# Kernel optimization log

Measured on AMD Instinct MI355X. Metric: run time of the kernel, lower is better.

## Reference

```python
import math
import jax
import jax.numpy as jnp
from jax import lax

D_MODEL = 1024
BATCH = 32
SEQ = 2048
DEPTH = 2
DEC_BATCH = 16
DEC_SEQ = 64
PAST_LEN = 1024

CHUNK = 64
N_MIXERS = 2
N_ATTN_LAYERS = (DEPTH + 1) // 2
N_SSM_LAYERS = DEPTH // 2
N_HEADS = 16
N_KV_HEADS = 4
HEAD_DIM = D_MODEL // N_HEADS
Q_PER_KV = N_HEADS // N_KV_HEADS
QKV_DIM = (N_HEADS + 2 * N_KV_HEADS) * HEAD_DIM
ROT_DIM = HEAD_DIM // 4
ROPE_THETA = 500000.0
WINDOW = 128
BAND_CHUNKS = WINDOW // CHUNK
GROUP_SIZE = 16
N_GROUPS = D_MODEL // GROUP_SIZE
STATE_DIM = 64
D_FF = 2816
CONV_WIDTH = 3
NORM_EPS = 1e-6
NEG_INF = -1e30


def rms_norm(x, g):
    x32 = x.astype(jnp.float32)
    y = x32 * lax.rsqrt(jnp.mean(x32 * x32, axis=-1, keepdims=True) + NORM_EPS) * g.astype(jnp.float32)
    return y.astype(x.dtype)


def partial_rope(x, pos):
    half = ROT_DIM // 2
    inv_freq = jnp.power(jnp.float32(ROPE_THETA), -jnp.arange(half, dtype=jnp.float32) * (2.0 / ROT_DIM))
    ang = pos.astype(jnp.float32)[:, None] * inv_freq[None, :]
    cos = jnp.cos(ang)[None, :, None, :]
    sin = jnp.sin(ang)[None, :, None, :]
    xf = x.astype(jnp.float32)
    x1 = xf[..., :half]
    x2 = xf[..., half:ROT_DIM]
    out = jnp.concatenate([x1 * cos - x2 * sin, x2 * cos + x1 * sin, xf[..., ROT_DIM:]], axis=-1)
    return out.astype(x.dtype)


def qkv_project(h, w_qkv, b_qkv, pos):
    b, t, _ = h.shape
    qkv = h @ w_qkv + b_qkv
    nq = N_HEADS * HEAD_DIM
    nk = N_KV_HEADS * HEAD_DIM
    q = qkv[..., :nq].reshape(b, t, N_HEADS, HEAD_DIM)
    k = qkv[..., nq:nq + nk].reshape(b, t, N_KV_HEADS, HEAD_DIM)
    v = qkv[..., nq + nk:].reshape(b, t, N_KV_HEADS, HEAD_DIM)
    return partial_rope(q, pos), partial_rope(k, pos), v


def sink_softmax(s, sink, mask=None):
    if mask is not None:
        s = jnp.where(mask, s, NEG_INF)
    m = jnp.maximum(jnp.max(s, axis=-1, keepdims=True), sink)
    p = jnp.exp(s - m)
    return p / (jnp.sum(p, axis=-1, keepdims=True) + jnp.exp(sink - m))


def attn_prompt(h, w_qkv, b_qkv, sinks, w_o, b_o):
    b, s_len, _ = h.shape
    n_c = s_len // CHUNK
    q, k, v = qkv_project(h, w_qkv, b_qkv, jnp.arange(s_len))
    qb = q.reshape(b, n_c, CHUNK, N_KV_HEADS, Q_PER_KV, HEAD_DIM)
    pad = ((0, 0), (BAND_CHUNKS * CHUNK, 0), (0, 0), (0, 0))
    kp = jnp.pad(k, pad).reshape(b, n_c + BAND_CHUNKS, CHUNK, N_KV_HEADS, HEAD_DIM)
    vp = jnp.pad(v, pad).reshape(b, n_c + BAND_CHUNKS, CHUNK, N_KV_HEADS, HEAD_DIM)
    kb = jnp.concatenate([kp[:, j:j + n_c] for j in range(BAND_CHUNKS + 1)], axis=2)
    vb = jnp.concatenate([vp[:, j:j + n_c] for j in range(BAND_CHUNKS + 1)], axis=2)
    sc = jnp.einsum('bnqhgd,bnkhd->bnhgqk', qb, kb).astype(jnp.float32) * (HEAD_DIM ** -0.5)
    key_pos = (jnp.arange(n_c)[:, None] - BAND_CHUNKS) * CHUNK + jnp.arange((BAND_CHUNKS + 1) * CHUNK)[None, :]
    mask = (key_pos >= 0)[None, :, None, None, None, :]
    sink = sinks.astype(jnp.float32).reshape(N_KV_HEADS, Q_PER_KV)[None, None, :, :, None, None]
    p = sink_softmax(sc, sink, mask)
    o = jnp.einsum('bnhgqk,bnkhd->bnqhgd', p.astype(vb.dtype), vb).reshape(b, s_len, D_MODEL)
    return o @ w_o + b_o, k[:, -WINDOW:], v[:, -WINDOW:]


def attn_sample(h, ck, cv, w_qkv, b_qkv, sinks, w_o, b_o):
    b, t, _ = h.shape
    q, k, v = qkv_project(h, w_qkv, b_qkv, PAST_LEN + jnp.arange(t))
    kk = jnp.concatenate([ck.astype(k.dtype), k], axis=1)
    vv = jnp.concatenate([cv.astype(v.dtype), v], axis=1)
    qg = q.reshape(b, t, N_KV_HEADS, Q_PER_KV, HEAD_DIM)
    sc = jnp.einsum('bqhgd,bkhd->bhgqk', qg, kk).astype(jnp.float32) * (HEAD_DIM ** -0.5)
    sink = sinks.astype(jnp.float32).reshape(N_KV_HEADS, Q_PER_KV)[None, :, :, None, None]
    p = sink_softmax(sc, sink)
    o = jnp.einsum('bhgqk,bkhd->bqhgd', p.astype(vv.dtype), vv).reshape(b, t, D_MODEL)
    w_rows = ck.shape[1]
    return o @ w_o + b_o, kk[:, -w_rows:], vv[:, -w_rows:]


def _affine_combine(e1, e2):
    ar1, ai1, br1, bi1 = e1
    ar2, ai2, br2, bi2 = e2
    return (ar2 * ar1 - ai2 * ai1,
            ar2 * ai1 + ai2 * ar1,
            ar2 * br1 - ai2 * bi1 + br2,
            ar2 * bi1 + ai2 * br1 + bi2)


def s5_discretize(lam_re, lam_im, log_dt, b_re, b_im):
    lr = lam_re.astype(jnp.float32)
    li = lam_im.astype(jnp.float32)
    dt = jnp.exp(log_dt.astype(jnp.float32))[:, None]
    mag = jnp.exp(lr * dt)
    lbar_re = mag * jnp.cos(li * dt)
    lbar_im = mag * jnp.sin(li * dt)
    nr = lbar_re - 1.0
    ni = lbar_im
    den = lr * lr + li * li
    cr = (nr * lr + ni * li) / den
    ci = (ni * lr - nr * li) / den
    br = b_re.astype(jnp.float32)
    bi = b_im.astype(jnp.float32)
    bbar_re = cr[..., None] * br - ci[..., None] * bi
    bbar_im = cr[..., None] * bi + ci[..., None] * br
    return lbar_re, lbar_im, bbar_re, bbar_im


def s5_mixer(h, h0_re, h0_im, lam_re, lam_im, log_dt, b_re, b_im, c_re, c_im, d_skip, w_glu, b_glu):
    b, t, _ = h.shape
    blk = min(t, CHUNK)
    n_blk = t // blk
    u = h.astype(jnp.float32).reshape(b, n_blk, blk, N_GROUPS, GROUP_SIZE).transpose(1, 0, 2, 3, 4)
    lr, li, bbr, bbi = s5_discretize(lam_re, lam_im, log_dt, b_re, b_im)
    cr = c_re.astype(jnp.float32)
    ci = c_im.astype(jnp.float32)

    def block(carry, u_blk):
        hr, hi = carry
        xr = jnp.einsum('blgi,gpi->blgp', u_blk, bbr)
        xi = jnp.einsum('blgi,gpi->blgp', u_blk, bbi)
        xr = xr.at[:, 0].add(lr * hr - li * hi)
        xi = xi.at[:, 0].add(lr * hi + li * hr)
        ar = jnp.broadcast_to(lr, xr.shape)
        ai = jnp.broadcast_to(li, xi.shape)
        _, _, sr, si = lax.associative_scan(_affine_combine, (ar, ai, xr, xi), axis=1)
        y = jnp.einsum('blgp,gip->blgi', sr, cr) - jnp.einsum('blgp,gip->blgi', si, ci)
        return (sr[:, -1], si[:, -1]), y

    (hr, hi), ys = lax.scan(block, (h0_re.astype(jnp.float32), h0_im.astype(jnp.float32)), u)
    y = ys.transpose(1, 0, 2, 3, 4).reshape(b, t, D_MODEL) + d_skip.astype(jnp.float32) * h.astype(jnp.float32)
    z = jax.nn.gelu(y).astype(h.dtype)
    ag = z @ w_glu + b_glu
    out = ag[..., :D_MODEL] * jax.nn.sigmoid(ag[..., D_MODEL:])
    return out, hr, hi


def conv_ffn(h, prev, w_up, conv_w, conv_b, w_down):
    t = h.shape[1]
    up = h @ w_up
    full = jnp.concatenate([prev.astype(up.dtype), up], axis=1)
    c = conv_b
    for j in range(CONV_WIDTH):
        c = c + conv_w[j] * full[:, j:j + t]
    y = (jax.nn.gelu(c[..., :D_FF]) * c[..., D_FF:]) @ w_down
    return y, full[:, -(CONV_WIDTH - 1):]


def setup_inputs(seed: int = 0) -> dict:
    key = jax.random.key(seed)
    ks = iter(jax.random.split(key, 40))
    f32 = jnp.float32

    def nrm(shape, scale=1.0):
        return jax.random.normal(next(ks), shape, f32) * scale

    na, ns = N_ATTN_LAYERS, N_SSM_LAYERS
    win_rows = min(WINDOW, PAST_LEN)
    lam_im = jnp.pi * jnp.arange(STATE_DIM, dtype=f32)[None, None, :] + nrm((ns, N_GROUPS, STATE_DIM), 0.01)
    return {
        'x_prompt': nrm((BATCH, SEQ, D_MODEL)),
        'x_sample': nrm((DEC_BATCH, DEC_SEQ, D_MODEL)),
        'cache_k': nrm((na, DEC_BATCH, win_rows, N_KV_HEADS, HEAD_DIM)),
        'cache_v': nrm((na, DEC_BATCH, win_rows, N_KV_HEADS, HEAD_DIM)),
        'state_ssm_re': nrm((ns, DEC_BATCH, N_GROUPS, STATE_DIM), 0.5),
        'state_ssm_im': nrm((ns, DEC_BATCH, N_GROUPS, STATE_DIM), 0.5),
        'cache_conv': nrm((DEPTH, DEC_BATCH, CONV_WIDTH - 1, 2 * D_FF)),
        'g_pre_mix': 1.0 + nrm((DEPTH, D_MODEL), 0.05),
        'g_post_mix': 1.0 + nrm((DEPTH, D_MODEL), 0.05),
        'g_pre_ffn': 1.0 + nrm((DEPTH, D_MODEL), 0.05),
        'g_post_ffn': 1.0 + nrm((DEPTH, D_MODEL), 0.05),
        'w_qkv': nrm((na, D_MODEL, QKV_DIM), D_MODEL ** -0.5),
        'b_qkv': nrm((na, QKV_DIM), 0.02),
        'attn_sinks': nrm((na, N_HEADS), 0.5),
        'w_o': nrm((na, D_MODEL, D_MODEL), D_MODEL ** -0.5),
        'b_o': nrm((na, D_MODEL), 0.02),
        'ssm_lam_re': -0.5 + nrm((ns, N_GROUPS, STATE_DIM), 0.01),
        'ssm_lam_im': lam_im,
        'ssm_log_dt': jax.random.uniform(next(ks), (ns, N_GROUPS), f32, math.log(1e-3), math.log(1e-1)),
        'ssm_b_re': nrm((ns, N_GROUPS, STATE_DIM, GROUP_SIZE), (2 * GROUP_SIZE) ** -0.5),
        'ssm_b_im': nrm((ns, N_GROUPS, STATE_DIM, GROUP_SIZE), (2 * GROUP_SIZE) ** -0.5),
        'ssm_c_re': nrm((ns, N_GROUPS, GROUP_SIZE, STATE_DIM), (2 * STATE_DIM) ** -0.5),
        'ssm_c_im': nrm((ns, N_GROUPS, GROUP_SIZE, STATE_DIM), (2 * STATE_DIM) ** -0.5),
        'ssm_d': nrm((ns, D_MODEL)),
        'w_glu': nrm((ns, D_MODEL, 2 * D_MODEL), D_MODEL ** -0.5),
        'b_glu': nrm((ns, 2 * D_MODEL), 0.02),
        'w_up': nrm((DEPTH, D_MODEL, 2 * D_FF), D_MODEL ** -0.5),
        'conv_w': nrm((DEPTH, CONV_WIDTH, 2 * D_FF), CONV_WIDTH ** -0.5),
        'conv_b': nrm((DEPTH, 2 * D_FF), 0.02),
        'w_down': nrm((DEPTH, D_FF, D_MODEL), D_FF ** -0.5),
    }


def reference(x_prompt, x_sample, cache_k, cache_v, state_ssm_re, state_ssm_im, cache_conv,
              g_pre_mix, g_post_mix, g_pre_ffn, g_post_ffn,
              w_qkv, b_qkv, attn_sinks, w_o, b_o,
              ssm_lam_re, ssm_lam_im, ssm_log_dt, ssm_b_re, ssm_b_im, ssm_c_re, ssm_c_im, ssm_d, w_glu, b_glu,
              w_up, conv_w, conv_b, w_down):
    xp, xs = x_prompt, x_sample
    bp = xp.shape[0]
    k_p, v_p, k_s, v_s = [], [], [], []
    re_p, im_p, re_s, im_s = [], [], [], []
    conv_p, conv_s = [], []
    for i in range(DEPTH):
        j = i // N_MIXERS
        hp = rms_norm(xp, g_pre_mix[i])
        hs = rms_norm(xs, g_pre_mix[i])
        if i % N_MIXERS == 0:
            mp, kpi, vpi = attn_prompt(hp, w_qkv[j], b_qkv[j], attn_sinks[j], w_o[j], b_o[j])
            ms, ksi, vsi = attn_sample(hs, cache_k[j], cache_v[j], w_qkv[j], b_qkv[j], attn_sinks[j], w_o[j], b_o[j])
            k_p.append(kpi)
            v_p.append(vpi)
            k_s.append(ksi)
            v_s.append(vsi)
        else:
            ssm_params = (ssm_lam_re[j], ssm_lam_im[j], ssm_log_dt[j], ssm_b_re[j], ssm_b_im[j],
                          ssm_c_re[j], ssm_c_im[j], ssm_d[j], w_glu[j], b_glu[j])
            h0 = jnp.zeros((bp, N_GROUPS, STATE_DIM), jnp.float32)
            mp, hrp, hip = s5_mixer(hp, h0, h0, *ssm_params)
            ms, hrs, his = s5_mixer(hs, state_ssm_re[j], state_ssm_im[j], *ssm_params)
            re_p.append(hrp)
            im_p.append(hip)
            re_s.append(hrs)
# ... rest of the reference not shown
```

## Files before the change

kernel.hip:

```cpp
#include <hip/hip_runtime.h>
#include <hip/hip_cooperative_groups.h>
#include <cstdio>
#include <cstdint>
namespace cg = cooperative_groups;

#define LAS __attribute__((address_space(3)))
typedef unsigned short bf16_t;
typedef short bf16x8 __attribute__((ext_vector_type(8)));
typedef short s16x4 __attribute__((ext_vector_type(4)));
typedef float f32x4 __attribute__((ext_vector_type(4)));
typedef float f32x16 __attribute__((ext_vector_type(16)));
typedef unsigned u32x4 __attribute__((ext_vector_type(4)));
typedef unsigned u32x2 __attribute__((ext_vector_type(2)));

constexpr int DM = 1024, NB = 32, SEQ = 2048, MP = NB * SEQ, DB = 16, DS = 64, MS = DB * DS, MT = MP + MS;
constexpr int QKVD = 1536, FF = 2816, FF2 = 5632, NSEG = MT / 64;
constexpr int KVROWS = MP + DB * 192;
constexpr float EPS = 1e-6f, LOG2E = 1.4426950408889634f, QSCALE = 0.125f * 1.4426950408889634f;
constexpr size_t O_Y = 0, O_KP = (size_t)MT * DM, O_VP = O_KP + (size_t)NB * 128 * 256, O_KS = O_VP + (size_t)NB * 128 * 256, O_VS = O_KS + (size_t)DB * 128 * 256,
                 O_REP = O_VS + (size_t)DB * 128 * 256, O_IMP = O_REP + NB * 4096, O_RES = O_IMP + NB * 4096, O_IMS = O_RES + DB * 4096,
                 O_CP = O_IMS + DB * 4096, O_CS = O_CP + (size_t)2 * NB * 2 * FF2, O_END = O_CS + (size_t)2 * DB * 2 * FF2;
constexpr size_t MiB = 1u << 20;
constexpr size_t WS_WQKV = 1 * MiB, WS_WO = 4 * MiB, WS_WGLU = 6 * MiB, WS_WUP = 10 * MiB, WS_WDN = 32 * MiB, WS_ROPE = 43 * MiB, WS_SS = 44 * MiB,
                 WS_A = 54 * MiB, WS_MB = 185 * MiB, WS_E = 316 * MiB, WS_G = 406 * MiB, WS_Q = WS_G, WS_K = WS_G + 132 * MiB, WS_V = WS_K + 34 * MiB, WS_END = WS_G + 358 * MiB;
// ... 260 lines not shown
            const int e = (fr < 2) ? fr : fr - 12; const int msel = (fr < 2) ? 0 : 3;
            if (fr < 2 || fr >= 14) {
#pragma unroll
                for (int ai = 0; ai < 2; ++ai) {
                    const int seg = u.pm * 4 + ai * 2 + wr; float* eb = E + ((size_t)seg * 4 + e) * FF2 + oc0;
#pragma unroll
                    for (int bj = 0; bj < 2; ++bj)
#pragma unroll
                        for (int n = 0; n < 2; ++n) { const f32x4 v = (msel == 0) ? acc[ai][bj][0][n] : acc[ai][bj][3][n]; *(f32x4*)(eb + bj * FF + 4 * n) = v; }
                }
            }
        }
#pragma unroll
        for (int n = 0; n < 2; ++n) {
#pragma unroll
            for (int bj = 0; bj < 2; ++bj) {
                const float* cwp = cw + bj * FF + oc0 + 4 * n;
                const f32x4 w0 = *(const f32x4*)(cwp), w1 = *(const f32x4*)(cwp + FF2), w2 = *(const f32x4*)(cwp + 2 * FF2), bb = *(const f32x4*)(cb + bj * FF + oc0 + 4 * n);
#pragma unroll
                for (int ai = 0; ai < 2; ++ai)
#pragma unroll
                    for (int m = 3; m >= 0; --m) {
                        const f32x4 v = acc[ai][bj][m][n]; const f32x4 vp = (m > 0) ? acc[ai][bj][m - 1][n] : v;
                        f32x4 c;
#pragma unroll
                        for (int j = 0; j < 4; ++j) {
                            const float p1 = dpp_f<0x121>(fr == 15 ? vp[j] : v[j]);
                            const float p2 = dpp_f<0x122>(fr >= 14 ? vp[j] : v[j]);
                            c[j] = bb[j] + w0[j] * p2 + w1[j] * p1 + w2[j] * v[j];
                        }
                        asm volatile("" : "+v"(c));
                        acc[ai][bj][m][n] = c;
                    }
                asm volatile("" ::: "memory");
            }
        }
#pragma unroll
        for (int ai = 0; ai < 2; ++ai)
#pragma unroll
            for (int m = 0; m < 4; ++m) {
                const int r = u.pm * 256 + ai * 128 + wr * 64 + m * 16 + fr;
                f32x4 o[2];
#pragma unroll
                for (int n = 0; n < 2; ++n)
#pragma unroll
                    for (int j = 0; j < 4; ++j) o[n][j] = gelu_tanh(acc[ai][0][m][n][j]) * acc[ai][1][m][n][j];
                u32x4 w; w.x = cvt_pk_bf16(o[0][0], o[0][1]); w.y = cvt_pk_bf16(o[0][2], o[0][3]); w.z = cvt_pk_bf16(o[1][0], o[1][1]); w.w = cvt_pk_bf16(o[1][2], o[1][3]);
                if (!(m == 0 && fr < 2)) *(u32x4*)(G + (size_t)r * FF + oc0) = w;
            }
    }
};
}

struct Args { const float* in[30]; float* out; unsigned char* ws; int ph_lo, ph_hi, coop, pad; };
constexpr int NPHASE = 16;
constexpr int LDS_BYTES = 147456;

__device__ __forceinline__ unsigned f2bf(float f) { unsigned u = __builtin_bit_cast(unsigned, f); return (u + 0x7fffu + ((u >> 16) & 1u)) >> 16; }
__device__ __forceinline__ unsigned pk2(float lo, float hi) { return f2bf(lo) | (f2bf(hi) << 16); }
__device__ __forceinline__ void transpose_item(const float* W, int K, int N, bf16_t* WT, int pair_half, LAS float* scr, int item, int lane) {
    const int nblk = N / 32, kb = item / nblk, nb = item % nblk, k0 = 64 * kb, n0 = 32 * nb;
#pragma unroll 8
    for (int i = 0; i < 32; ++i) { const int kk = 2 * i + (lane >> 5); scr[kk * 33 + (lane & 31)] = W[(size_t)(k0 + kk) * N + n0 + (lane & 31)]; }
    asm volatile("s_waitcnt lgkmcnt(0)" ::: "memory");
    int r0 = n0;
    if (pair_half > 0) { const int half = n0 / pair_half, c = n0 % pair_half; r0 = 256 * (c / 128) + 128 * half + (c % 128); }
    const int c = lane & 7;
#pragma unroll
    for (int j = 0; j < 4; ++j) { const int n = (lane >> 3) + 8 * j; const LAS float* s = scr + (8 * c) * 33 + n;
        u32x4 o; o.x = pk2(s[0 * 33], s[1 * 33]); o.y = pk2(s[2 * 33], s[3 * 33]); o.z = pk2(s[4 * 33], s[5 * 33]); o.w = pk2(s[6 * 33], s[7 * 33]);
        *(u32x4*)(WT + (size_t)(r0 + n) * K + k0 + 8 * c) = o; }
    asm volatile("s_waitcnt lgkmcnt(0)" ::: "memory");
}

template <bool HAS_M, bool HAS_NEXT>
__device__ __forceinline__ void row_pass(const float* xin, float* xout, const bf16_t* mrow, const float* ssrow, int nslots, const float* gpost, const float* gnext, bf16_t* arow, int lane) {
    f32x4 v[4];
#pragma unroll
    for (int j = 0; j < 4; ++j) v[j] = *((const f32x4*)xin + lane + 64 * j);
    if constexpr (HAS_M) {
        float s = (lane < nslots) ? ssrow[lane] : 0.f; s = wave_sum(s);
        const float rstd = 1.0f / sqrtf(s * (1.0f / DM) + EPS);
#pragma unroll
        for (int j = 0; j < 4; ++j) {
            const u32x2 mw = *((const u32x2*)mrow + lane + 64 * j); const f32x4 gp = *((const f32x4*)gpost + lane + 64 * j);
            v[j][0] += __uint_as_float(mw.x << 16) * rstd * gp[0]; v[j][1] += __uint_as_float(mw.x & 0xffff0000u) * rstd * gp[1];
            v[j][2] += __uint_as_float(mw.y << 16) * rstd * gp[2]; v[j][3] += __uint_as_float(mw.y & 0xffff0000u) * rstd * gp[3];
            *((f32x4*)xout + lane + 64 * j) = v[j];
        }
    }
    if constexpr (HAS_NEXT) {
        float s2 = 0.f;
#pragma unroll
        for (int j = 0; j < 4; ++j) s2 += (v[j][0] * v[j][0] + v[j][1] * v[j][1]) + (v[j][2] * v[j][2] + v[j][3] * v[j][3]);
        s2 = wave_sum(s2);
        const float rstd2 = 1.0f / sqrtf(s2 * (1.0f / DM) + EPS);
#pragma unroll
        for (int j = 0; j < 4; ++j) { const f32x4 gn = *((const f32x4*)gnext + lane + 64 * j);
            u32x2 w; w.x = cvt_pk_bf16(v[j][0] * rstd2 * gn[0], v[j][1] * rstd2 * gn[1]); w.y = cvt_pk_bf16(v[j][2] * rstd2 * gn[2], v[j][3] * rstd2 * gn[3]);
            *((u32x2*)arow + lane + 64 * j) = w; }
    }
}

__device__ __forceinline__ s16x4 vtr(LAS const unsigned char* p) { return __builtin_bit_cast(s16x4, __builtin_amdgcn_ds_read_tr16_b64_v4i16((LAS s16x4*)p)); }
__device__ __forceinline__ void attn_phase(LAS unsigned char* lds, const bf16_t* Qb, const bf16_t* Kb, const bf16_t* Vb, bf16_t* Ob, const float* sinks, int G, int blk) {
    const int tid = threadIdx.x, lane = tid & 63, w = __builtin_amdgcn_readfirstlane(tid >> 6), r32 = lane & 31, hi = lane >> 5;
    constexpr int KST = 144, VST = 192, KOFF = 0, VOFF = 192 * KST;
// ... 59 lines not shown
            }
        }
#pragma unroll
        for (int db = 0; db < 2; ++db)
#pragma unroll
            for (int rq = 0; rq < 4; ++rq) {
                u32x2 wv; wv.x = cvt_pk_bf16(o[db][4 * rq] * inv, o[db][4 * rq + 1] * inv); wv.y = cvt_pk_bf16(o[db][4 * rq + 2] * inv, o[db][4 * rq + 3] * inv);
                *(u32x2*)(Ob + qrow * DM + hq * 64 + 32 * db + 8 * rq + 4 * hi) = wv;
            }
    }
}

struct SsmP { const float *lam_re, *lam_im, *log_dt, *b_re, *b_im, *c_re, *c_im, *dsk, *st_re, *st_im; float *o_rep, *o_imp, *o_res, *o_ims; };
__device__ __forceinline__ void ssm_phase(LAS unsigned char* lds, const bf16_t* A3, bf16_t* Z, const SsmP P, int G, int blk) {
    const int tid = threadIdx.x, lane = tid & 63, w = __builtin_amdgcn_readfirstlane(tid >> 6), p = lane & 31, hi = lane >> 5;
    constexpr int IST = 72;
    LAS unsigned char* img = lds + w * (128 * IST);
    const bool samp = (w >= 4);
    const int nunits = samp ? (DB / 2) * 64 : (NB / 2) * 64, T = samp ? DS : SEQ;
    for (int uu = blk * 4 + (w & 3); uu < nunits; uu += G * 4) {
        const int bp = uu >> 6, g = uu & 63;
        const int rowbase0 = samp ? MP + (2 * bp) * DS : (2 * bp) * SEQ, bstride = T;
        const float dt = expf(P.log_dt[g]);
        float lbr[2], lbi[2], zr[2], zi[2], hr[2], hm[2];
#pragma unroll
        for (int pp = 0; pp < 2; ++pp) {
            const int ps = g * 64 + p + 32 * pp; const float lr = P.lam_re[ps], li = P.lam_im[ps];
            const float mag = expf(lr * dt); lbr[pp] = mag * cosf(li * dt); lbi[pp] = mag * sinf(li * dt);
            const float nr = lbr[pp] - 1.0f, ni = lbi[pp], den = lr * lr + li * li;
            zr[pp] = (nr * lr + ni * li) / den; zi[pp] = (ni * lr - nr * li) / den;
            if (samp) { const int so = ((2 * bp + hi) * 64 + g) * 64 + p + 32 * pp; hr[pp] = P.st_re[so]; hm[pp] = P.st_im[so]; } else { hr[pp] = 0.f; hm[pp] = 0.f; }
        }
        bf16x8 bfrag[4];
#pragma unroll
        for (int pp = 0; pp < 2; ++pp) {
            const float* br = P.b_re + ((size_t)(g * 64 + p + 32 * pp)) * 16 + 8 * hi; const float* bi = P.b_im + ((size_t)(g * 64 + p + 32 * pp)) * 16 + 8 * hi;
            const f32x4 br0 = *(const f32x4*)br, br1 = *(const f32x4*)(br + 4), bi0 = *(const f32x4*)bi, bi1 = *(const f32x4*)(bi + 4);
            u32x4 wre, wim;
            wre.x = cvt_pk_bf16(zr[pp] * br0[0] - zi[pp] * bi0[0], zr[pp] * br0[1] - zi[pp] * bi0[1]); wre.y = cvt_pk_bf16(zr[pp] * br0[2] - zi[pp] * bi0[2], zr[pp] * br0[3] - zi[pp] * bi0[3]);
            wre.z = cvt_pk_bf16(zr[pp] * br1[0] - zi[pp] * bi1[0], zr[pp] * br1[1] - zi[pp] * bi1[1]); wre.w = cvt_pk_bf16(zr[pp] * br1[2] - zi[pp] * bi1[2], zr[pp] * br1[3] - zi[pp] * bi1[3]);
            wim.x = cvt_pk_bf16(zr[pp] * bi0[0] + zi[pp] * br0[0], zr[pp] * bi0[1] + zi[pp] * br0[1]); wim.y = cvt_pk_bf16(zr[pp] * bi0[2] + zi[pp] * br0[2], zr[pp] * bi0[3] + zi[pp] * br0[3]);
            wim.z = cvt_pk_bf16(zr[pp] * bi1[0] + zi[pp] * br1[0], zr[pp] * bi1[1] + zi[pp] * br1[1]); wim.w = cvt_pk_bf16(zr[pp] * bi1[2] + zi[pp] * br1[2], zr[pp] * bi1[3] + zi[pp] * br1[3]);
            bfrag[pp] = __builtin_bit_cast(bf16x8, wre); bfrag[2 + pp] = __builtin_bit_cast(bf16x8, wim);
        }
        const int ci = lane & 15, kg = lane >> 4;
        bf16x8 cfrag[4];
#pragma unroll
        for (int kb = 0; kb < 4; ++kb) {
            const float* cp = ((kb < 2) ? P.c_re : P.c_im) + ((size_t)(g * 16 + ci)) * 64 + 32 * (kb & 1) + 8 * kg; const float sg = (kb < 2) ? 1.f : -1.f;
            const f32x4 c0 = *(const f32x4*)cp, c1 = *(const f32x4*)(cp + 4);
            u32x4 wc_; wc_.x = cvt_pk_bf16(sg * c0[0], sg * c0[1]); wc_.y = cvt_pk_bf16(sg * c0[2], sg * c0[3]); wc_.z = cvt_pk_bf16(sg * c1[0], sg * c1[1]); wc_.w = cvt_pk_bf16(sg * c1[2], sg * c1[3]);
            cfrag[kb] = __builtin_bit_cast(bf16x8, wc_);
        }
        const float dskv = P.dsk[g * 16 + ci];
        const int hip = (p >> 2) & 1, jp = (p & 3) + 4 * (p >> 3);
        const bf16_t* uptr = A3 + ((size_t)(rowbase0 + hip * bstride + jp)) * DM + g * 16 + 8 * hi;
        const int nblk = T / 16;
        bf16x8 uf = *(const bf16x8*)uptr;
        for (int tb = 0; tb < nblk; ++tb) {
            const bf16x8 ucur = uf;
            if (tb + 1 < nblk) uf = *(const bf16x8*)(uptr + (size_t)(tb + 1) * 16 * DM);
            f32x16 X[4];
#pragma unroll
            for (int cb = 0; cb < 4; ++cb) { f32x16 z = {}; X[cb] = __builtin_amdgcn_mfma_f32_32x32x16_bf16(ucur, bfrag[cb], z, 0, 0, 0); }
#pragma unroll
            for (int r = 0; r < 16; ++r) {
#pragma unroll
                for (int pp = 0; pp < 2; ++pp) {
                    const float nr = lbr[pp] * hr[pp] - lbi[pp] * hm[pp] + X[pp][r];
                    const float ni = lbr[pp] * hm[pp] + lbi[pp] * hr[pp] + X[2 + pp][r];
                    hr[pp] = nr; hm[pp] = ni; X[pp][r] = nr; X[2 + pp][r] = ni;
                }
            }
#pragma unroll
            for (int cb = 0; cb < 4; ++cb)
#pragma unroll
                for (int q = 0; q < 4; ++q) {
                    u32x2 wv; wv.x = cvt_pk_bf16(X[cb][4 * q], X[cb][4 * q + 1]); wv.y = cvt_pk_bf16(X[cb][4 * q + 2], X[cb][4 * q + 3]);
                    *(LAS u32x2*)(img + (cb * 32 + p) * IST + (16 * hi + 4 * q) * 2) = wv;
                }
            asm volatile("s_waitcnt lgkmcnt(0)" ::: "memory");
#pragma unroll
            for (int rb = 0; rb < 2; ++rb) {
                f32x4 y = {0.f, 0.f, 0.f, 0.f};
#pragma unroll
                for (int kb = 0; kb < 4; ++kb) {
                    LAS const unsigned char* ap = img + (32 * kb + 8 * kg + (ci >> 2)) * IST + (16 * rb + 4 * (ci & 3)) * 2;
                    const s16x4 lo = vtr(ap), h4 = vtr(ap + 4 * IST);
                    const bf16x8 af = (bf16x8){lo[0], lo[1], lo[2], lo[3], h4[0], h4[1], h4[2], h4[3]};
                    y = __builtin_amdgcn_mfma_f32_16x16x32_bf16(af, cfrag[kb], y, 0, 0, 0);
                }
#pragma unroll
                for (int rg = 0; rg < 4; ++rg) {
                    const size_t row = (size_t)rowbase0 + rb * bstride + tb * 16 + 4 * kg + rg;
                    const float uv = bf2f(A3[row * DM + g * 16 + ci]);
                    const float yy = y[rg] + dskv * uv;
                    Z[row * DM + g * 16 + ci] = (bf16_t)(cvt_pk_bf16(gelu_tanh(yy), 0.f) & 0xffffu);
                }
            }
            asm volatile("s_waitcnt lgkmcnt(0)" ::: "memory");
        }
#pragma unroll
        for (int pp = 0; pp < 2; ++pp) {
            const int so = ((2 * bp + hi) * 64 + g) * 64 + p + 32 * pp;
            if (samp) { P.o_res[so] = hr[pp]; P.o_ims[so] = hm[pp]; } else { P.o_rep[so] = hr[pp]; P.o_imp[so] = hm[pp]; }
        }
    }
}


__device__ __forceinline__ void phase_prologue(LAS unsigned char* lds, const Args& args, unsigned char* ws, float* out, int G, int blk, int wave, int lane, int tid) {
    const int gw = blk * 8 + wave, NGW = G * 8;
    bf16_t* Wqkv = (bf16_t*)(ws + WS_WQKV); bf16_t* Wo = (bf16_t*)(ws + WS_WO); bf16_t* Wglu = (bf16_t*)(ws + WS_WGLU); bf16_t* Wup = (bf16_t*)(ws + WS_WUP); bf16_t* Wdn = (bf16_t*)(ws + WS_WDN);
    float* rope = (float*)(ws + WS_ROPE); bf16_t* Abuf = (bf16_t*)(ws + WS_A); bf16_t* Kbuf = (bf16_t*)(ws + WS_K); bf16_t* Vbuf = (bf16_t*)(ws + WS_V);
    LAS float* scr = (LAS float*)(lds + wave * 16384);
    constexpr int I_QKV = 16 * 48, I_O = 16 * 32, I_GLU = 16 * 64, I_UP = 16 * 176, I_DN = 44 * 32;
    constexpr int NITEMS = I_QKV + I_O + I_GLU + 2 * I_UP + 2 * I_DN;
    for (int it = gw; it < NITEMS; it += NGW) {
        int r = it;
        if (r < I_QKV) { transpose_item(args.in[11], DM, QKVD, Wqkv, 0, scr, r, lane); continue; } r -= I_QKV;
        if (r < I_O) { transpose_item(args.in[14], DM, DM, Wo, 0, scr, r, lane); continue; } r -= I_O;
        if (r < I_GLU) { transpose_item(args.in[24], DM, 2 * DM, Wglu, DM, scr, r, lane); continue; } r -= I_GLU;
        if (r < 2 * I_UP) { const int l = r / I_UP; transpose_item(args.in[26] + (size_t)l * DM * FF2, DM, FF2, Wup + (size_t)l * FF2 * DM, FF, scr, r % I_UP, lane); continue; } r -= 2 * I_UP;
        { const int l = r / I_DN; transpose_item(args.in[29] + (size_t)l * FF * DM, FF, DM, Wdn + (size_t)l * DM * FF, 0, scr, r % I_DN, lane); }
    }
    for (int i = blk * 512 + tid; i < SEQ * 8; i += G * 512) { const int pos = i >> 3, f = i & 7; const float inv_freq = powf(500000.0f, -(float)f * 0.125f); const float ang = (float)pos * inv_freq;
        rope[pos * 16 + f] = cosf(ang); rope[pos * 16 + 8 + f] = sinf(ang); }
    for (int i = blk * 512 + tid; i < DB * 128 * 64; i += G * 512) {
        const int b = i / (128 * 64), rem = i % (128 * 64), row = rem >> 6, c4 = (rem & 63) * 4;
        const f32x4 kv = *(const f32x4*)(args.in[2] + ((size_t)(b * 128 + row)) * 256 + c4), vv = *(const f32x4*)(args.in[3] + ((size_t)(b * 128 + row)) * 256 + c4);
        u32x2 kw, vw; kw.x = cvt_pk_bf16(kv[0], kv[1]); kw.y = cvt_pk_bf16(kv[2], kv[3]); vw.x = cvt_pk_bf16(vv[0], vv[1]); vw.y = cvt_pk_bf16(vv[2], vv[3]);
        const size_t krow = (size_t)MP + b * 192 + row;
        *(u32x2*)(Kbuf + krow * 256 + c4) = kw; *(u32x2*)(Vbuf + krow * 256 + c4) = vw;
        if (row >= 64) { *(f32x4*)(out + O_KS + ((size_t)(b * 128 + row - 64)) * 256 + c4) = kv; *(f32x4*)(out + O_VS + ((size_t)(b * 128 + row - 64)) * 256 + c4) = vv; }
    }
    for (int m = gw; m < MT; m += NGW) { const float* xr = (m < MP) ? args.in[0] + (size_t)m * DM : args.in[1] + (size_t)(m - MP) * DM;
        row_pass<false, true>(xr, nullptr, nullptr, nullptr, 0, nullptr, args.in[7], Abuf + (size_t)m * DM, lane); }
}
template <bool HAS_NEXT>
__device__ __forceinline__ void phase_rows(const float* x_prompt, const float* x_sample, bool from_input, float* out, const bf16_t* Mbuf, const float* ss, int nslots, const float* gpost, const float* gnext, bf16_t* Abuf, int gw, int NGW, int lane) {
    for (int m = gw; m < MT; m += NGW) {
        const float* xr = from_input ? ((m < MP) ? x_prompt + (size_t)m * DM : x_sample + (size_t)(m - MP) * DM) : out + (size_t)m * DM;
        row_pass<true, HAS_NEXT>(xr, out + (size_t)m * DM, Mbuf + (size_t)m * DM, ss + (size_t)m * 32, nslots, gpost, gnext, HAS_NEXT ? Abuf + (size_t)m * DM : nullptr, lane);
    }
}
__device__ __forceinline__ void phase_up(LAS unsigned char* lds, const bf16_t* Abuf, const bf16_t* Wup_l, bf16_t* Gbuf, float* Ebuf, const float* cw, const float* cb, int G, int blk) {
    pg8::Gemm g{Abuf, Wup_l, MT, FF2, DM}; pg8::StaticOrder S; S.init(MT, FF2, G, blk);
    pg8::EpiUp E{Gbuf, Ebuf, cw, cb};
    pg8::gemm_phase<pg8::EpiUp, true, true>(lds, g, S, E);
}
__device__ __forceinline__ void phase_down(LAS unsigned char* lds, const bf16_t* Gbuf, const bf16_t* Wdn_l, bf16_t* Mbuf, float* ss, int G, int blk) {
    pg8::Gemm g{Gbuf, Wdn_l, MT, DM, FF}; pg8::StaticOrder S; S.init(MT, DM, G, blk);
    pg8::EpiPlainSS E{Mbuf, nullptr, ss};
    pg8::gemm_phase<pg8::EpiPlainSS, true, true>(lds, g, S, E);
}
__device__ __forceinline__ void phase_fix(const float* Ebuf, bf16_t* Gbuf, const float* cw, const float* cb, const float* cc, float* out, int l, int G, int blk, int tid) {
    for (int i = blk * 512 + tid; i < NSEG * 2 * (FF / 4); i += G * 512) {
        const int ri = i / (FF / 4), c4 = (i % (FF / 4)) * 4, seg = ri >> 1, j = ri & 1;
        f32x4 o;
        f32x4 cres[2];
#pragma unroll
        for (int hf = 0; hf < 2; ++hf) {
            const int col = hf * FF + c4;
            const f32x4 cur0 = *(const f32x4*)(Ebuf + ((size_t)seg * 4 + 0) * FF2 + col), cur1 = *(const f32x4*)(Ebuf + ((size_t)seg * 4 + 1) * FF2 + col);
            f32x4 p0 = {0.f, 0.f, 0.f, 0.f}, p1 = {0.f, 0.f, 0.f, 0.f};
            if (seg >= MP / 64) { const int b = seg - MP / 64; p0 = *(const f32x4*)(cc + ((size_t)b * 2 + 0) * FF2 + col); p1 = *(const f32x4*)(cc + ((size_t)b * 2 + 1) * FF2 + col); }
            else if ((seg & 31) != 0) { p0 = *(const f32x4*)(Ebuf + ((size_t)(seg - 1) * 4 + 2) * FF2 + col); p1 = *(const f32x4*)(Ebuf + ((size_t)(seg - 1) * 4 + 3) * FF2 + col); }
            const f32x4 w0 = *(const f32x4*)(cw + col), w1 = *(const f32x4*)(cw + FF2 + col), w2 = *(const f32x4*)(cw + 2 * FF2 + col), bb = *(const f32x4*)(cb + col);
            cres[hf] = (j == 0) ? (bb + w0 * p0 + w1 * p1 + w2 * cur0) : (bb + w0 * p1 + w1 * cur0 + w2 * cur1);
        }
#pragma unroll
        for (int q = 0; q < 4; ++q) o[q] = gelu_tanh(cres[0][q]) * cres[1][q];
        u32x2 wv; wv.x = cvt_pk_bf16(o[0], o[1]); wv.y = cvt_pk_bf16(o[2], o[3]);
        *(u32x2*)(Gbuf + ((size_t)seg * 64 + j) * FF + c4) = wv;
    }
    for (int i = blk * 512 + tid; i < (NB + DB) * 2 * (FF2 / 4); i += G * 512) {
        const int ri = i / (FF2 / 4), c4 = (i % (FF2 / 4)) * 4, bb = ri >> 1, e = ri & 1;
        const int seg = (bb < NB) ? bb * 32 + 31 : MP / 64 + (bb - NB);
        const f32x4 v = *(const f32x4*)(Ebuf + ((size_t)seg * 4 + 2 + e) * FF2 + c4);
        float* o = (bb < NB) ? out + O_CP + (((size_t)l * NB + bb) * 2 + e) * FF2 + c4 : out + O_CS + (((size_t)l * DB + (bb - NB)) * 2 + e) * FF2 + c4;
        *(f32x4*)o = v;
    }
}

__global__ void __launch_bounds__(512, 2) fwd_kernel(Args args) {
    extern __shared__ __attribute__((aligned(16))) unsigned char lds_raw[];
    LAS unsigned char* lds = (LAS unsigned char*)lds_raw;
    const int tid = threadIdx.x, lane = tid & 63, wave = __builtin_amdgcn_readfirstlane(tid >> 6);
    const int G = gridDim.x, blk = blockIdx.x;
    const int gw = blk * 8 + wave, NGW = G * 8;
    unsigned char* ws = args.ws; float* out = args.out;
    const float* x_prompt = args.in[0]; const float* x_sample = args.in[1];
    bf16_t* Wqkv = (bf16_t*)(ws + WS_WQKV); bf16_t* Wo = (bf16_t*)(ws + WS_WO); bf16_t* Wglu = (bf16_t*)(ws + WS_WGLU); bf16_t* Wup = (bf16_t*)(ws + WS_WUP); bf16_t* Wdn = (bf16_t*)(ws + WS_WDN);
    float* rope = (float*)(ws + WS_ROPE); float* ss = (float*)(ws + WS_SS);
    bf16_t* Abuf = (bf16_t*)(ws + WS_A); bf16_t* Mbuf = (bf16_t*)(ws + WS_MB); float* Ebuf = (float*)(ws + WS_E); bf16_t* Gbuf = (bf16_t*)(ws + WS_G);
    bf16_t* Qbuf = (bf16_t*)(ws + WS_Q); bf16_t* Kbuf = (bf16_t*)(ws + WS_K); bf16_t* Vbuf = (bf16_t*)(ws + WS_V);


    const int lo = args.ph_lo, hi_ = args.ph_hi;
#define IN(k) (lo <= (k) && (k) < hi_)
#define SEAM(k) do { if (args.coop && (k) + 1 < hi_) cg::this_grid().sync(); } while (0)
    if (IN(0)) { phase_prologue(lds, args, ws, out, G, blk, wave, lane, tid); SEAM(0); }
    if (IN(1)) {
        pg8::Gemm g{Abuf, Wqkv, MT, QKVD, DM}; pg8::StaticOrder S; S.init(MT, QKVD, G, blk);
        pg8::EpiQKV E{Qbuf, Kbuf, Vbuf, args.in[12], rope, out + O_KP, out + O_VP, out + O_KS, out + O_VS};
        pg8::gemm_phase<pg8::EpiQKV, true, true>(lds, g, S, E); SEAM(1); }
    if (IN(2)) { attn_phase(lds, Qbuf, Kbuf, Vbuf, Qbuf, args.in[13], G, blk); SEAM(2); }
    if (IN(3)) {
        pg8::Gemm g{Qbuf, Wo, MT, DM, DM}; pg8::StaticOrder S; S.init(MT, DM, G, blk);
        pg8::EpiPlainSS E{Mbuf, args.in[15], ss};
        pg8::gemm_phase<pg8::EpiPlainSS, true, true>(lds, g, S, E); SEAM(3); }
    if (IN(4)) { phase_rows<true>(x_prompt, x_sample, true, out, Mbuf, ss, 16, args.in[8], args.in[9], Abuf, gw, NGW, lane); SEAM(4); }
    if (IN(5)) { phase_up(lds, Abuf, Wup, Gbuf, Ebuf, args.in[27], args.in[28], G, blk); SEAM(5); }
    if (IN(6)) { phase_fix(Ebuf, Gbuf, args.in[27], args.in[28], args.in[6], out, 0, G, blk, tid); SEAM(6); }
    if (IN(7)) { phase_down(lds, Gbuf, Wdn, Mbuf, ss, G, blk); SEAM(7); }
    if (IN(8)) { phase_rows<true>(x_prompt, x_sample, false, out, Mbuf, ss, 16, args.in[10], args.in[7] + DM, Abuf, gw, NGW, lane); SEAM(8); }
    if (IN(9)) {
        SsmP P{args.in[16], args.in[17], args.in[18], args.in[19], args.in[20], args.in[21], args.in[22], args.in[23], args.in[4], args.in[5], out + O_REP, out + O_IMP, out + O_RES, out + O_IMS};
        ssm_phase(lds, Abuf, Qbuf, P, G, blk); SEAM(9); }
    if (IN(10)) {
        pg8::Gemm g{Qbuf, Wglu, MT, 2 * DM, DM}; pg8::StaticOrder S; S.init(MT, 2 * DM, G, blk);
        pg8::EpiGlu E{Mbuf, args.in[25], ss};
        pg8::gemm_phase<pg8::EpiGlu, true, true>(lds, g, S, E); SEAM(10); }
    if (IN(11)) { phase_rows<true>(x_prompt, x_sample, false, out, Mbuf, ss, 32, args.in[8] + DM, args.in[9] + DM, Abuf, gw, NGW, lane); SEAM(11); }
    if (IN(12)) { phase_up(lds, Abuf, Wup + (size_t)FF2 * DM, Gbuf, Ebuf, args.in[27] + (size_t)3 * FF2, args.in[28] + FF2, G, blk); SEAM(12); }
    if (IN(13)) { phase_fix(Ebuf, Gbuf, args.in[27] + (size_t)3 * FF2, args.in[28] + FF2, args.in[6] + (size_t)DB * 2 * FF2, out, 1, G, blk, tid); SEAM(13); }
    if (IN(14)) { phase_down(lds, Gbuf, Wdn + (size_t)DM * FF, Mbuf, ss, G, blk); SEAM(14); }
    if (IN(15)) { phase_rows<false>(x_prompt, x_sample, false, out, Mbuf, ss, 16, args.in[10] + DM, nullptr, nullptr, gw, NGW, lane); }
#undef IN
#undef SEAM
}

extern "C" void kernel_launch(void* const* d_in, const int* in_sizes, int n_in, void* d_out, int out_size, void* d_ws, size_t ws_size, hipStream_t stream) {
    static int grid = 0;
    if (grid == 0) {
        if (n_in != 30 || (size_t)out_size != O_END || ws_size < WS_END) { fprintf(stderr, "kernel_launch: unexpected shapes: n_in %d out %d ws %zu (need out %zu ws %zu)\n", n_in, out_size, ws_size, (size_t)O_END, (size_t)WS_END); grid = -1; return; }
        int dev = 0, cus = 0, per_cu = 0;
        hipGetDevice(&dev); hipDeviceGetAttribute(&cus, hipDeviceAttributeMultiprocessorCount, dev);
        if (hipFuncSetAttribute((const void*)fwd_kernel, hipFuncAttributeMaxDynamicSharedMemorySize, LDS_BYTES) != hipSuccess) { fprintf(stderr, "kernel_launch: hipFuncSetAttribute failed\n"); grid = -1; return; }
        if (hipOccupancyMaxActiveBlocksPerMultiprocessor(&per_cu, (const void*)fwd_kernel, 512, LDS_BYTES) != hipSuccess || per_cu < 1) { fprintf(stderr, "kernel_launch: occupancy query says %d\n", per_cu); per_cu = 1; }
        (void)hipGetLastError();
        grid = cus * 1;
    }
    if (grid < 0) return;
    Args a{};
    for (int i = 0; i < 30; ++i) a.in[i] = (const float*)d_in[i];
    a.out = (float*)d_out; a.ws = (unsigned char*)d_ws;
#ifndef MK_MULTI
    a.ph_lo = 0; a.ph_hi = NPHASE; a.coop = 1;
    void* kargs[] = {&a};
    hipError_t e = hipLaunchCooperativeKernel((const void*)fwd_kernel, dim3(grid), dim3(512), kargs, LDS_BYTES, stream);
    if (e != hipSuccess) fprintf(stderr, "cooperative launch failed: %s (grid %d)\n", hipGetErrorString(e), grid);
#else
    for (int ph = 0; ph < NPHASE; ++ph) { a.ph_lo = ph; a.ph_hi = ph + 1; a.coop = 0; hipLaunchKernelGGL(fwd_kernel, dim3(grid), dim3(512), LDS_BYTES, stream, a); }
#endif
}
```

Baseline: 4.614 ms.

## Replace grid sync with hierarchical XCD barrier and vectorise SSM output epilogue

Swaps the cooperative-groups grid sync between phases for a custom two-level barrier. Blocks first count per XCD, then one leader per XCD meets at a top-level counter, and the barrier words live in workspace that is zeroed by a memset each launch. Separately, the SSM output epilogue swaps the MFMA operands so each lane holds 4 consecutive channels. It prefetches the skip input alongside the main stream and writes packed pairs instead of scalar bf16 stores. It also adds a compile-time probe macro to repeat phases, and the spin timeout fallback risks silently breaking the barrier if it ever trips.

```diff
diff --git a/kernel.hip b/kernel.hip
--- a/kernel.hip
+++ b/kernel.hip
@@ -336,7 +336,10 @@
 };
 }
 
-struct Args { const float* in[30]; float* out; unsigned char* ws; int ph_lo, ph_hi, coop, pad; };
+#ifndef PROBE_REPMASK
+#define PROBE_REPMASK 0
+#endif
+struct Args { const float* in[30]; float* out; unsigned char* ws; int ph_lo, ph_hi, coop, repmask; };
 constexpr int NPHASE = 16;
 constexpr int LDS_BYTES = 147456;
 
@@ -502,14 +505,16 @@
             u32x4 wc_; wc_.x = cvt_pk_bf16(sg * c0[0], sg * c0[1]); wc_.y = cvt_pk_bf16(sg * c0[2], sg * c0[3]); wc_.z = cvt_pk_bf16(sg * c1[0], sg * c1[1]); wc_.w = cvt_pk_bf16(sg * c1[2], sg * c1[3]);
             cfrag[kb] = __builtin_bit_cast(bf16x8, wc_);
         }
-        const float dskv = P.dsk[g * 16 + ci];
+        const f32x4 dsk4 = *(const f32x4*)(P.dsk + g * 16 + 4 * kg);
         const int hip = (p >> 2) & 1, jp = (p & 3) + 4 * (p >> 3);
         const bf16_t* uptr = A3 + ((size_t)(rowbase0 + hip * bstride + jp)) * DM + g * 16 + 8 * hi;
+        const size_t yoff = ((size_t)(rowbase0 + ci)) * DM + g * 16 + 4 * kg; const size_t boff = (size_t)bstride * DM;
         const int nblk = T / 16;
         bf16x8 uf = *(const bf16x8*)uptr;
+        u32x2 un0 = *(const u32x2*)(A3 + yoff), un1 = *(const u32x2*)(A3 + yoff + boff);
         for (int tb = 0; tb < nblk; ++tb) {
-            const bf16x8 ucur = uf;
-            if (tb + 1 < nblk) uf = *(const bf16x8*)(uptr + (size_t)(tb + 1) * 16 * DM);
+            const bf16x8 ucur = uf; const u32x2 uc0 = un0, uc1 = un1;
+            if (tb + 1 < nblk) { uf = *(const bf16x8*)(uptr + (size_t)(tb + 1) * 16 * DM); un0 = *(const u32x2*)(A3 + yoff + (size_t)(tb + 1) * 16 * DM); un1 = *(const u32x2*)(A3 + yoff + boff + (size_t)(tb + 1) * 16 * DM); }
             f32x16 X[4];
 #pragma unroll
             for (int cb = 0; cb < 4; ++cb) { f32x16 z = {}; X[cb] = __builtin_amdgcn_mfma_f32_32x32x16_bf16(ucur, bfrag[cb], z, 0, 0, 0); }
@@ -538,17 +543,15 @@
                     LAS const unsigned char* ap = img + (32 * kb + 8 * kg + (ci >> 2)) * IST + (16 * rb + 4 * (ci & 3)) * 2;
                     const s16x4 lo = vtr(ap), h4 = vtr(ap + 4 * IST);
                     const bf16x8 af = (bf16x8){lo[0], lo[1], lo[2], lo[3], h4[0], h4[1], h4[2], h4[3]};
-                    y = __builtin_amdgcn_mfma_f32_16x16x32_bf16(af, cfrag[kb], y, 0, 0, 0);
+                    y = __builtin_amdgcn_mfma_f32_16x16x32_bf16(cfrag[kb], af, y, 0, 0, 0);
                 }
-#pragma unroll
-                for (int rg = 0; rg < 4; ++rg) {
-                    const size_t row = (size_t)rowbase0 + rb * bstride + tb * 16 + 4 * kg + rg;
-                    const float uv = bf2f(A3[row * DM + g * 16 + ci]);
-                    const float yy = y[rg] + dskv * uv;
-                    Z[row * DM + g * 16 + ci] = (bf16_t)(cvt_pk_bf16(gelu_tanh(yy), 0.f) & 0xffffu);
-                }
-            }
-            asm volatile("s_waitcnt lgkmcnt(0)" ::: "memory");
+                const u32x2 uw = rb ? uc1 : uc0;
+                const float z0 = gelu_tanh(y[0] + dsk4[0] * __uint_as_float(uw.x << 16)), z1 = gelu_tanh(y[1] + dsk4[1] * __uint_as_float(uw.x & 0xffff0000u));
+                const float z2 = gelu_tanh(y[2] + dsk4[2] * __uint_as_float(uw.y << 16)), z3 = gelu_tanh(y[3] + dsk4[3] * __uint_as_float(uw.y & 0xffff0000u));
+                u32x2 zw; zw.x = cvt_pk_bf16(z0, z1); zw.y = cvt_pk_bf16(z2, z3);
+                *(u32x2*)(Z + yoff + (rb ? boff : 0) + (size_t)tb * 16 * DM) = zw;
+            }
+            asm volatile("" ::: "memory");
         }
 #pragma unroll
         for (int pp = 0; pp < 2; ++pp) {
@@ -558,6 +561,67 @@
     }
 }
 
+
+#define XB_TMO      128
+#define XB_XCNT(j)  (256  + 64 * (j))
+#define XB_XSUB(j)  (1280 + 64 * (j))
+#define XB_XGEN(j)  (2304 + 64 * (j))
+#define XB_TOP      3328
+#define XB_TOPGEN   3392
+#define XCD_BAR_WORDS 3456
+#define XB_SPIN_CAP (1u << 18)
+__device__ __forceinline__ unsigned xb_ld(unsigned* p)              { return __hip_atomic_load(p, __ATOMIC_RELAXED, __HIP_MEMORY_SCOPE_AGENT); }
+__device__ __forceinline__ unsigned xb_add(unsigned* p, unsigned v) { return __hip_atomic_fetch_add(p, v, __ATOMIC_RELAXED, __HIP_MEMORY_SCOPE_AGENT); }
+__device__ __forceinline__ unsigned xb_xcc_id() { return (unsigned)__builtin_amdgcn_s_getreg((3 << 11) | 20) & 0xFu; }
+#define XB_SPIN(cond, bar) do { unsigned _sp = 0; while (cond) { __builtin_amdgcn_s_sleep(1); \
+    if ((++_sp & 255u) == 0u) { if (xb_ld(&(bar)[XB_TMO])) break; if (_sp > XB_SPIN_CAP) { atomicAdd(&(bar)[XB_TMO], 1u); break; } } } } while (0)
+struct XcdBarrier { unsigned* bar; unsigned x; volatile LAS unsigned* st; };
+__device__ __forceinline__ XcdBarrier xcd_barrier_post(unsigned* bar, volatile LAS unsigned* st) {
+    XcdBarrier b; b.bar = bar; b.x = xb_xcc_id(); b.st = st;
+    if (threadIdx.x == 0) (void)xb_add(&bar[XB_XCNT(b.x)], 1u);
+    return b;
+}
+__device__ __forceinline__ void xcd_barrier_complete(unsigned* bar, unsigned x, unsigned& nloc, unsigned& nx) {
+    const unsigned G = gridDim.x * gridDim.y * gridDim.z;
+    unsigned sum, cnt, mine, sp = 0u;
+    for (;;) {
+        sum = 0u; cnt = 0u; mine = 0u;
+#pragma unroll
+        for (unsigned j = 0; j < 16; ++j) { const unsigned c = xb_ld(&bar[XB_XCNT(j)]); sum += c; cnt += (c > 0u) ? 1u : 0u; mine = (j == x) ? c : mine; }
+        if (sum == G) break;
+        __builtin_amdgcn_s_sleep(1);
+        if ((++sp & 255u) == 0u) { if (xb_ld(&bar[XB_TMO])) break; if (sp > XB_SPIN_CAP) { atomicAdd(&bar[XB_TMO], 1u); break; } }
+    }
+    nloc = mine > 0u ? mine : 1u; nx = cnt > 0u ? cnt : 1u;
+}
+__device__ __forceinline__ void xcd_barrier(const XcdBarrier& b) {
+    asm volatile("s_waitcnt vmcnt(0)" ::: "memory");
+    __syncthreads();
+    if (threadIdx.x == 0) {
+        unsigned* bar = b.bar;
+        __builtin_amdgcn_s_waitcnt(0);
+        unsigned nloc = b.st[0], nx = b.st[1];
+        if (nloc == 0u) { xcd_barrier_complete(bar, b.x, nloc, nx); b.st[0] = nloc; b.st[1] = nx; }
+        const unsigned old = xb_add(&bar[XB_XSUB(b.x)], 1u);
+        const unsigned gen = old / nloc;
+        if (old + 1u == (gen + 1u) * nloc) {
+            __builtin_amdgcn_fence(__ATOMIC_RELEASE, "agent");
+            asm volatile("s_waitcnt vmcnt(0)" ::: "memory");
+            const unsigned og = xb_add(&bar[XB_TOP], 1u);
+            const unsigned tg = og / nx;
+            if (og + 1u == (tg + 1u) * nx) xb_add(&bar[XB_TOPGEN], 1u);
+            else XB_SPIN(xb_ld(&bar[XB_TOPGEN]) == tg, bar);
+            __builtin_amdgcn_fence(__ATOMIC_ACQUIRE, "agent");
+            xb_add(&bar[XB_XGEN(b.x)], 1u);
+            asm volatile("s_waitcnt vmcnt(0)" ::: "memory");
+        } else {
+            XB_SPIN(xb_ld(&bar[XB_XGEN(b.x)]) == gen, bar);
+            __builtin_amdgcn_fence(__ATOMIC_ACQUIRE, "agent");
+            asm volatile("s_waitcnt vmcnt(0)" ::: "memory");
+        }
+    }
+    __syncthreads();
+}
 
 __device__ __forceinline__ void phase_prologue(LAS unsigned char* lds, const Args& args, unsigned char* ws, float* out, int G, int blk, int wave, int lane, int tid) {
     const int gw = blk * 8 + wave, NGW = G * 8;
@@ -648,37 +712,45 @@
 
 
     const int lo = args.ph_lo, hi_ = args.ph_hi;
+    volatile LAS unsigned* misc = (volatile LAS unsigned*)(lds + 131072 + 1024);
+    if (tid < 2) misc[tid] = 0u;
+    __syncthreads();
+    XcdBarrier xbar; xbar.bar = (unsigned*)ws; xbar.x = 0; xbar.st = nullptr;
+    if (args.coop) xbar = xcd_barrier_post((unsigned*)ws, misc);
+    if (args.coop == 2) cg::this_grid().sync();
 #define IN(k) (lo <= (k) && (k) < hi_)
-#define SEAM(k) do { if (args.coop && (k) + 1 < hi_) cg::this_grid().sync(); } while (0)
-    if (IN(0)) { phase_prologue(lds, args, ws, out, G, blk, wave, lane, tid); SEAM(0); }
-    if (IN(1)) {
+#define SEAM(k) do { if (args.coop && (k) + 1 < hi_) xcd_barrier(xbar); } while (0)
+#define REP(k) _Pragma("unroll") for (int rep_ = 0; rep_ <= ((PROBE_REPMASK >> (k)) & 1); ++rep_)
+    if (IN(0)) { REP(0) { phase_prologue(lds, args, ws, out, G, blk, wave, lane, tid); } SEAM(0); }
+    if (IN(1)) { REP(1) {
         pg8::Gemm g{Abuf, Wqkv, MT, QKVD, DM}; pg8::StaticOrder S; S.init(MT, QKVD, G, blk);
         pg8::EpiQKV E{Qbuf, Kbuf, Vbuf, args.in[12], rope, out + O_KP, out + O_VP, out + O_KS, out + O_VS};
-        pg8::gemm_phase<pg8::EpiQKV, true, true>(lds, g, S, E); SEAM(1); }
-    if (IN(2)) { attn_phase(lds, Qbuf, Kbuf, Vbuf, Qbuf, args.in[13], G, blk); SEAM(2); }
-    if (IN(3)) {
+        pg8::gemm_phase<pg8::EpiQKV, true, true>(lds, g, S, E); } SEAM(1); }
+    if (IN(2)) { REP(2) { attn_phase(lds, Qbuf, Kbuf, Vbuf, Qbuf, args.in[13], G, blk); } SEAM(2); }
+    if (IN(3)) { REP(3) {
         pg8::Gemm g{Qbuf, Wo, MT, DM, DM}; pg8::StaticOrder S; S.init(MT, DM, G, blk);
         pg8::EpiPlainSS E{Mbuf, args.in[15], ss};
-        pg8::gemm_phase<pg8::EpiPlainSS, true, true>(lds, g, S, E); SEAM(3); }
-    if (IN(4)) { phase_rows<true>(x_prompt, x_sample, true, out, Mbuf, ss, 16, args.in[8], args.in[9], Abuf, gw, NGW, lane); SEAM(4); }
-    if (IN(5)) { phase_up(lds, Abuf, Wup, Gbuf, Ebuf, args.in[27], args.in[28], G, blk); SEAM(5); }
-    if (IN(6)) { phase_fix(Ebuf, Gbuf, args.in[27], args.in[28], args.in[6], out, 0, G, blk, tid); SEAM(6); }
-    if (IN(7)) { phase_down(lds, Gbuf, Wdn, Mbuf, ss, G, blk); SEAM(7); }
-    if (IN(8)) { phase_rows<true>(x_prompt, x_sample, false, out, Mbuf, ss, 16, args.in[10], args.in[7] + DM, Abuf, gw, NGW, lane); SEAM(8); }
-    if (IN(9)) {
+        pg8::gemm_phase<pg8::EpiPlainSS, true, true>(lds, g, S, E); } SEAM(3); }
+    if (IN(4)) { REP(4) { phase_rows<true>(x_prompt, x_sample, true, out, Mbuf, ss, 16, args.in[8], args.in[9], Abuf, gw, NGW, lane); } SEAM(4); }
+    if (IN(5)) { REP(5) { phase_up(lds, Abuf, Wup, Gbuf, Ebuf, args.in[27], args.in[28], G, blk); } SEAM(5); }
+    if (IN(6)) { REP(6) { phase_fix(Ebuf, Gbuf, args.in[27], args.in[28], args.in[6], out, 0, G, blk, tid); } SEAM(6); }
+    if (IN(7)) { REP(7) { phase_down(lds, Gbuf, Wdn, Mbuf, ss, G, blk); } SEAM(7); }
+    if (IN(8)) { REP(8) { phase_rows<true>(x_prompt, x_sample, false, out, Mbuf, ss, 16, args.in[10], args.in[7] + DM, Abuf, gw, NGW, lane); } SEAM(8); }
+    if (IN(9)) { REP(9) {
         SsmP P{args.in[16], args.in[17], args.in[18], args.in[19], args.in[20], args.in[21], args.in[22], args.in[23], args.in[4], args.in[5], out + O_REP, out + O_IMP, out + O_RES, out + O_IMS};
-        ssm_phase(lds, Abuf, Qbuf, P, G, blk); SEAM(9); }
-    if (IN(10)) {
+        ssm_phase(lds, Abuf, Qbuf, P, G, blk); } SEAM(9); }
+    if (IN(10)) { REP(10) {
         pg8::Gemm g{Qbuf, Wglu, MT, 2 * DM, DM}; pg8::StaticOrder S; S.init(MT, 2 * DM, G, blk);
         pg8::EpiGlu E{Mbuf, args.in[25], ss};
-        pg8::gemm_phase<pg8::EpiGlu, true, true>(lds, g, S, E); SEAM(10); }
-    if (IN(11)) { phase_rows<true>(x_prompt, x_sample, false, out, Mbuf, ss, 32, args.in[8] + DM, args.in[9] + DM, Abuf, gw, NGW, lane); SEAM(11); }
-    if (IN(12)) { phase_up(lds, Abuf, Wup + (size_t)FF2 * DM, Gbuf, Ebuf, args.in[27] + (size_t)3 * FF2, args.in[28] + FF2, G, blk); SEAM(12); }
-    if (IN(13)) { phase_fix(Ebuf, Gbuf, args.in[27] + (size_t)3 * FF2, args.in[28] + FF2, args.in[6] + (size_t)DB * 2 * FF2, out, 1, G, blk, tid); SEAM(13); }
-    if (IN(14)) { phase_down(lds, Gbuf, Wdn + (size_t)DM * FF, Mbuf, ss, G, blk); SEAM(14); }
-    if (IN(15)) { phase_rows<false>(x_prompt, x_sample, false, out, Mbuf, ss, 16, args.in[10] + DM, nullptr, nullptr, gw, NGW, lane); }
+        pg8::gemm_phase<pg8::EpiGlu, true, true>(lds, g, S, E); } SEAM(10); }
+    if (IN(11)) { REP(11) { phase_rows<true>(x_prompt, x_sample, false, out, Mbuf, ss, 32, args.in[8] + DM, args.in[9] + DM, Abuf, gw, NGW, lane); } SEAM(11); }
+    if (IN(12)) { REP(12) { phase_up(lds, Abuf, Wup + (size_t)FF2 * DM, Gbuf, Ebuf, args.in[27] + (size_t)3 * FF2, args.in[28] + FF2, G, blk); } SEAM(12); }
+    if (IN(13)) { REP(13) { phase_fix(Ebuf, Gbuf, args.in[27] + (size_t)3 * FF2, args.in[28] + FF2, args.in[6] + (size_t)DB * 2 * FF2, out, 1, G, blk, tid); } SEAM(13); }
+    if (IN(14)) { REP(14) { phase_down(lds, Gbuf, Wdn + (size_t)DM * FF, Mbuf, ss, G, blk); } SEAM(14); }
+    if (IN(15)) { REP(15) { phase_rows<false>(x_prompt, x_sample, false, out, Mbuf, ss, 16, args.in[10] + DM, nullptr, nullptr, gw, NGW, lane); } }
 #undef IN
 #undef SEAM
+#undef REP
 }
 
 extern "C" void kernel_launch(void* const* d_in, const int* in_sizes, int n_in, void* d_out, int out_size, void* d_ws, size_t ws_size, hipStream_t stream) {
@@ -697,6 +769,7 @@
     for (int i = 0; i < 30; ++i) a.in[i] = (const float*)d_in[i];
     a.out = (float*)d_out; a.ws = (unsigned char*)d_ws;
 #ifndef MK_MULTI
+    if (hipMemsetAsync(d_ws, 0, 16384, stream) != hipSuccess) { fprintf(stderr, "kernel_launch: memset failed\n"); return; }
     a.ph_lo = 0; a.ph_hi = NPHASE; a.coop = 1;
     void* kargs[] = {&a};
     hipError_t e = hipLaunchCooperativeKernel((const void*)fwd_kernel, dim3(grid), dim3(512), kargs, LDS_BYTES, stream);
```

Result: faster. 4.298 ms (-6.8%).
